# Performance work log

Measured on AMD Instinct MI355X. Metric: run time of the kernel, lower is better.

Reference implementation:

```python
"""Hybrid streaming encoder trunk, one inference step for two request groups.

Each layer is a single mixer sub-layer with DeepNorm post-normalisation:
    x <- LayerNorm(ALPHA * x + W_out(sig(g_A) * y_attn + sig(g_B) * y_gmlp))
where both branches read the same residual stream x through ONE combined input
projection whose columns hold [q | k | v | attn_gate | u | v_gmlp | gmlp_gate | merge_gate_A | merge_gate_B].
  branch A: differential attention (4 heads, two 64-dim softmax maps per head, 128-dim values,
            learned lambda, per-head RMS sub-norm, (1 - lambda_init) scale), rotary on q/k,
            block-causal chunk mask (CHUNK = 64), SiLU gate path, projected to D_MODEL.
  branch B: chunked gMLP spatial gating (chunks of 128 positions, 4 channel groups of 128,
            lower-triangular 128x128 position mixing per group + per-position bias),
            u * (W_s LN(v) + b), SiLU gate path, projected to D_MODEL.

Inputs:
  x_prompt (BATCH, SEQ, D_MODEL), x_sample (DEC_BATCH, DEC_SEQ, D_MODEL)
  cache_k  (DEPTH, DEC_BATCH, PAST_LEN, 2*N_HEADS, HEAD_DIM)   rotated sub-keys of the past frames
  cache_v  (DEPTH, DEC_BATCH, PAST_LEN, N_HEADS, 2*HEAD_DIM)   values of the past frames
  weights stacked over DEPTH.
Outputs (tuple):
  y_prompt        (BATCH, SEQ, D_MODEL)
  y_sample        (DEC_BATCH, DEC_SEQ, D_MODEL)
  new_k_prompt    (DEPTH, BATCH, SEQ, 2*N_HEADS, HEAD_DIM)
  new_v_prompt    (DEPTH, BATCH, SEQ, N_HEADS, 2*HEAD_DIM)
  new_k_sample    (DEPTH, DEC_BATCH, DEC_SEQ, 2*N_HEADS, HEAD_DIM)
  new_v_sample    (DEPTH, DEC_BATCH, DEC_SEQ, N_HEADS, 2*HEAD_DIM)
  new_gv_sample   (DEPTH, DEC_BATCH, DEC_SEQ, GMLP_WIDTH)  normalised gMLP v rows of the open 128-chunk
"""
import math, functools
import jax, jax.numpy as jnp
from jax import lax

D_MODEL = 1024
BATCH = 1
SEQ = 16384
DEPTH = 4
DEC_BATCH = 32
DEC_SEQ = 32
PAST_LEN = 1024

CHUNK = 64
N_HEADS = 4
HEAD_DIM = 64
ATTN_WIDTH = N_HEADS * 2 * HEAD_DIM
GMLP_CHUNK = 128
GMLP_GROUPS = 4
GMLP_WIDTH = 512
GMLP_GROUP_DIM = GMLP_WIDTH // GMLP_GROUPS
ROPE_THETA = 10000.0
Q_BLOCK = 128
ALPHA = (2 * DEPTH) ** 0.25
BETA = (8 * DEPTH) ** -0.25
LN_EPS = 1e-5
SCALE = HEAD_DIM ** -0.5
IN_WIDTH = 4 * ATTN_WIDTH + 3 * GMLP_WIDTH + 2 * D_MODEL
SPLITS = (ATTN_WIDTH, 2 * ATTN_WIDTH, 3 * ATTN_WIDTH, 4 * ATTN_WIDTH,
          4 * ATTN_WIDTH + GMLP_WIDTH, 4 * ATTN_WIDTH + 2 * GMLP_WIDTH,
          4 * ATTN_WIDTH + 3 * GMLP_WIDTH, 4 * ATTN_WIDTH + 3 * GMLP_WIDTH + D_MODEL)


def layernorm(x, g, b):
    xf = x.astype(jnp.float32)
    mu = jnp.mean(xf, -1, keepdims=True)
    var = jnp.mean(jnp.square(xf - mu), -1, keepdims=True)
    return ((xf - mu) * lax.rsqrt(var + LN_EPS) * g.astype(jnp.float32) + b.astype(jnp.float32)).astype(x.dtype)


def rmsnorm(x, g):
    xf = x.astype(jnp.float32)
    return (xf * lax.rsqrt(jnp.mean(jnp.square(xf), -1, keepdims=True) + LN_EPS) * g.astype(jnp.float32)).astype(x.dtype)


def rope(x, pos):
    half = HEAD_DIM // 2
    inv = ROPE_THETA ** (-jnp.arange(half, dtype=jnp.float32) / half)
    ang = pos.astype(jnp.float32)[:, None] * inv[None, :]
    cos = jnp.cos(ang)[None, :, None, :]
    sin = jnp.sin(ang)[None, :, None, :]
    x1 = x[..., :half].astype(jnp.float32)
    x2 = x[..., half:].astype(jnp.float32)
    return jnp.concatenate([x1 * cos - x2 * sin, x2 * cos + x1 * sin], -1).astype(x.dtype)


def diff_combine(s, lam, v):
    n, _, q, l = s.shape
    p = jax.nn.softmax(s, axis=-1).reshape(n, N_HEADS, 2, q, l)
    a = p[:, :, 0] - lam * p[:, :, 1]
    return jnp.einsum("nhqk,nkhe->nqhe", a.astype(v.dtype), v)


def diff_attn_prompt(q, k, v, lam):
    b, s = q.shape[:2]
    nb = s // Q_BLOCK
    qb = q.reshape(b, nb, Q_BLOCK, 2 * N_HEADS, HEAD_DIM).transpose(1, 0, 2, 3, 4)
    k_chunk = jnp.arange(s) // CHUNK

    def block(args):
        qi, i = args
        q_chunk = (i * Q_BLOCK + jnp.arange(Q_BLOCK)) // CHUNK
        mask = k_chunk[None, :] <= q_chunk[:, None]
        sc = jnp.einsum("bqhd,bkhd->bhqk", qi, k).astype(jnp.float32) * SCALE
        sc = jnp.where(mask[None, None], sc, -jnp.inf)
        return diff_combine(sc, lam, v)

    out = lax.map(block, (qb, jnp.arange(nb)))
    return out.transpose(1, 0, 2, 3, 4).reshape(b, s, N_HEADS, 2 * HEAD_DIM)


def diff_attn_sample(q, k, v, lam, ck, cv):
    kk = jnp.concatenate([ck.astype(k.dtype), k], axis=1)
    vv = jnp.concatenate([cv.astype(v.dtype), v], axis=1)
    sc = jnp.einsum("nqhd,nkhd->nhqk", q, kk).astype(jnp.float32) * SCALE
    return diff_combine(sc, lam, vv)


def sgu_prompt(vn, ws, bs):
    b, s, _ = vn.shape
    vc = vn.reshape(b, s // GMLP_CHUNK, GMLP_CHUNK, GMLP_GROUPS, GMLP_GROUP_DIM)
    out = jnp.einsum("gij,bcjgd->bcigd", ws.astype(vn.dtype), vc) + bs.T.astype(vn.dtype)[None, None, :, :, None]
    return out.reshape(b, s, GMLP_WIDTH)


def sgu_sample(vn, ws, bs):
    n, t, _ = vn.shape
    vc = vn.reshape(n, t, GMLP_GROUPS, GMLP_GROUP_DIM)
    out = jnp.einsum("gij,njgd->nigd", ws[:, :t, :t].astype(vn.dtype), vc) + bs[:, :t].T.astype(vn.dtype)[None, :, :, None]
    return out.reshape(n, t, GMLP_WIDTH)


def mixer_layer(x, pos, w_in, w_oa, w_og, w_out, lq1, lk1, lq2, lk2, subln_w,
                sgu_g, sgu_b, ln_g, ln_b, lam_init, attn_fn, sgu_fn):
    n, t, _ = x.shape
    h = x @ w_in
    q, k, va, ga, u, vg, gg, ma, mb = jnp.split(h, SPLITS, axis=-1)
    q = rope(q.reshape(n, t, 2 * N_HEADS, HEAD_DIM), pos)
    k = rope(k.reshape(n, t, 2 * N_HEADS, HEAD_DIM), pos)
    va = va.reshape(n, t, N_HEADS, 2 * HEAD_DIM)
    lam = (jnp.exp(jnp.sum(lq1.astype(jnp.float32) * lk1.astype(jnp.float32)))
           - jnp.exp(jnp.sum(lq2.astype(jnp.float32) * lk2.astype(jnp.float32))) + lam_init)
    o = attn_fn(q, k, va, lam)
    o = rmsnorm(o, subln_w) * (1.0 - lam_init)
    y_a = (o.reshape(n, t, ATTN_WIDTH) * jax.nn.silu(ga)) @ w_oa
    vn = layernorm(vg, sgu_g, sgu_b)
    y_g = (u * sgu_fn(vn) * jax.nn.silu(gg)) @ w_og
    merged = jax.nn.sigmoid(ma) * y_a + jax.nn.sigmoid(mb) * y_g
    x_new = layernorm(ALPHA * x + merged @ w_out, ln_g, ln_b)
    return x_new, k, va, vn


def setup_inputs(seed: int = 0) -> dict:
    key = jax.random.key(seed)
    ks = jax.random.split(key, 20)
    f32 = jnp.float32
    nrm = lambda k, shape: jax.random.normal(k, shape, dtype=f32)
    col_scale = jnp.ones((IN_WIDTH,), f32).at[2 * ATTN_WIDTH:3 * ATTN_WIDTH].set(BETA)
    return {
        "x_prompt": nrm(ks[0], (BATCH, SEQ, D_MODEL)),
        "x_sample": nrm(ks[1], (DEC_BATCH, DEC_SEQ, D_MODEL)),
        "cache_k": nrm(ks[2], (DEPTH, DEC_BATCH, PAST_LEN, 2 * N_HEADS, HEAD_DIM)),
        "cache_v": nrm(ks[3], (DEPTH, DEC_BATCH, PAST_LEN, N_HEADS, 2 * HEAD_DIM)) * BETA,
        "w_in": nrm(ks[4], (DEPTH, D_MODEL, IN_WIDTH)) * D_MODEL ** -0.5 * col_scale,
        "w_oa": nrm(ks[5], (DEPTH, ATTN_WIDTH, D_MODEL)) * ATTN_WIDTH ** -0.5 * BETA,
        "w_og": nrm(ks[6], (DEPTH, GMLP_WIDTH, D_MODEL)) * GMLP_WIDTH ** -0.5 * BETA,
        "w_out": nrm(ks[7], (DEPTH, D_MODEL, D_MODEL)) * D_MODEL ** -0.5 * BETA,
        "lambda_q1": nrm(ks[8], (DEPTH, HEAD_DIM)) * 0.1,
        "lambda_k1": nrm(ks[9], (DEPTH, HEAD_DIM)) * 0.1,
        "lambda_q2": nrm(ks[10], (DEPTH, HEAD_DIM)) * 0.1,
        "lambda_k2": nrm(ks[11], (DEPTH, HEAD_DIM)) * 0.1,
        "subln_w": 1.0 + 0.02 * nrm(ks[12], (DEPTH, 2 * HEAD_DIM)),
        "sgu_ln_g": 1.0 + 0.02 * nrm(ks[13], (DEPTH, GMLP_WIDTH)),
        "sgu_ln_b": 0.02 * nrm(ks[14], (DEPTH, GMLP_WIDTH)),
        "w_s": nrm(ks[15], (DEPTH, GMLP_GROUPS, GMLP_CHUNK, GMLP_CHUNK)) * GMLP_CHUNK ** -0.5,
        "b_s": 1.0 + 0.01 * nrm(ks[16], (DEPTH, GMLP_GROUPS, GMLP_CHUNK)),
        "ln_g": 1.0 + 0.02 * nrm(ks[17], (DEPTH, D_MODEL)),
        "ln_b": 0.02 * nrm(ks[18], (DEPTH, D_MODEL)),
    }


def reference(x_prompt, x_sample, cache_k, cache_v, w_in, w_oa, w_og, w_out,
              lambda_q1, lambda_k1, lambda_q2, lambda_k2, subln_w, sgu_ln_g, sgu_ln_b,
              w_s, b_s, ln_g, ln_b):
    pos_p = jnp.arange(x_prompt.shape[1])
    pos_s = PAST_LEN + jnp.arange(x_sample.shape[1])
    tril = jnp.tril(jnp.ones((GMLP_CHUNK, GMLP_CHUNK), dtype=bool))
    xp, xs = x_prompt, x_sample
    kp_l, vp_l, ks_l, vs_l, gs_l = [], [], [], [], []
    for l in range(DEPTH):
        lam_init = 0.8 - 0.6 * math.exp(-0.3 * l)
        ws_m = jnp.where(tril[None], w_s[l], 0.0)
        shared = (w_in[l], w_oa[l], w_og[l], w_out[l], lambda_q1[l], lambda_k1[l],
                  lambda_q2[l], lambda_k2[l], subln_w[l], sgu_ln_g[l], sgu_ln_b[l],
                  ln_g[l], ln_b[l], lam_init)
        xp, kp, vp, _ = mixer_layer(
            xp, pos_p, *shared, diff_attn_prompt,
            functools.partial(sgu_prompt, ws=ws_m, bs=b_s[l]))
        xs, ksn, vsn, gsn = mixer_layer(
            xs, pos_s, *shared,
            functools.partial(diff_attn_sample, ck=cache_k[l], cv=cache_v[l]),
            functools.partial(sgu_sample, ws=ws_m, bs=b_s[l]))
        kp_l.append(kp); vp_l.append(vp)
        ks_l.append(ksn); vs_l.append(vsn); gs_l.append(gsn)
    new_k_prompt = jnp.stack(kp_l)
    new_v_prompt = jnp.stack(vp_l)
    new_k_sample = jnp.stack(ks_l)
    new_v_sample = jnp.stack(vs_l)
    new_gv_sample = jnp.stack(gs_l)
    return (xp, xs, new_k_prompt, new_v_prompt, new_k_sample, new_v_sample, new_gv_sample)
```

## Files before the change

kernel.hip:

```cpp
#include <hip/hip_runtime.h>
#include <hip/hip_cooperative_groups.h>
#include <cstdio>
namespace cg = cooperative_groups;

#ifndef PROBE_REP
#define PROBE_REP -1
#endif
#ifndef MULTI_LAUNCH
#define MULTI_LAUNCH 0
#endif

#define DI __device__ __forceinline__
typedef unsigned short u16;
typedef __attribute__((ext_vector_type(8))) short bf16x8;
typedef __attribute__((ext_vector_type(4))) short s16x4;
typedef __attribute__((ext_vector_type(16))) float f32x16;
typedef __attribute__((ext_vector_type(2))) float f32x2;
typedef __attribute__((ext_vector_type(2))) __bf16 bf16x2_t;

constexpr int SEQ = 16384, MTOK = 17408, INW = 5632;
constexpr int C_K = 512, C_V = 1024, C_GA = 1536, C_U = 2048, C_VG = 2560, C_GG = 3072, C_MA = 3584, C_MB = 4608;
constexpr size_t OFF_KP = 17825792, OFF_VP = 51380224, OFF_KS = 84934656, OFF_VS = 87031808, OFF_GV = 89128960;
constexpr int SMEM_BYTES = 77824 + 64;
constexpr float ALPHA_RES = 1.681792830507429f;
constexpr float LN_EPS = 1e-5f;

struct Params {
  const float *x_prompt, *x_sample, *cache_k, *cache_v, *w_in, *w_oa, *w_og, *w_out;
  const float *lq1, *lk1, *lq2, *lk2, *subln_w, *sgu_g, *sgu_b, *w_s, *b_s, *ln_g, *ln_b;
  float* out;
  u16 *WinT, *WoaT, *WogT, *WoutT, *Xb, *H, *A1, *A2, *Mg;
  float *Xf, *Xpre, *rope, *lam;
  int* counters;
  unsigned* bar;
  int ph_lo, ph_hi;
};

DI unsigned pk(float a, float b) { f32x2 x = {a, b}; bf16x2_t y = __builtin_convertvector(x, bf16x2_t); return __builtin_bit_cast(unsigned, y); }
DI u16 f2bf(float a) { return (u16)(pk(a, 0.f) & 0xffffu); }
DI float bf2f(u16 h) { return __uint_as_float(((unsigned)h) << 16); }
DI float bflo(unsigned u) { return __uint_as_float(u << 16); }
DI float bfhi(unsigned u) { return __uint_as_float(u & 0xffff0000u); }
DI int tid() { int t = threadIdx.x; asm volatile("" : "+v"(t)); return t; }
DI int crow(int i, int hb) { return (i & 3) + 8 * (i >> 2) + 4 * hb; }
DI float sigmoidf_(float x) { return 1.f / (1.f + __expf(-x)); }
DI float siluf_(float x) { return x / (1.f + __expf(-x)); }
#define MFMA(a, b, c) __builtin_amdgcn_mfma_f32_32x32x16_bf16((a), (b), (c), 0, 0, 0)
typedef __attribute__((address_space(3))) s16x4 lds_s16x4;
typedef __attribute__((address_space(3))) unsigned lds_u32;
DI void glds16(const void* g, unsigned lds_base) {
  unsigned sv;
  asm volatile("s_mov_b32 %0, m0\n\ts_mov_b32 m0, %2\n\ts_nop 0\n\tglobal_load_lds_dwordx4 %1, off\n\ts_mov_b32 m0, %0" : "=&s"(sv) : "v"(g), "s"(lds_base) : "memory");
}
DI unsigned lds_addr(const void* p) { return (unsigned)(size_t)(__attribute__((address_space(3))) const unsigned char*)p; }
DI s16x4 tr_read(const u16* p) { return __builtin_amdgcn_ds_read_tr16_b64_v4i16((lds_s16x4*)p); }
DI bf16x8 cat8(s16x4 lo, s16x4 hi) { return __builtin_shufflevector(lo, hi, 0, 1, 2, 3, 4, 5, 6, 7); }


#define XB_TMO      128
#define XB_XCNT(j)  (256  + 64 * (j))
#define XB_XSUB(j)  (1280 + 64 * (j))
#define XB_XGEN(j)  (2304 + 64 * (j))
#define XB_TOP      3328
#define XB_TOPGEN   3392
#define XCD_BAR_WORDS 3456
#define XB_SPIN_CAP (1u << 24)
#define LAS __attribute__((address_space(3)))
DI unsigned xb_ld(unsigned* p)              { return __hip_atomic_load(p, __ATOMIC_RELAXED, __HIP_MEMORY_SCOPE_AGENT); }
DI unsigned xb_add(unsigned* p, unsigned v) { return __hip_atomic_fetch_add(p, v, __ATOMIC_RELAXED, __HIP_MEMORY_SCOPE_AGENT); }
DI unsigned xb_xcc_id() { return (unsigned)__builtin_amdgcn_s_getreg((3 << 11) | 20) & 0xFu; }
#define XB_SPIN(cond, bar) do { unsigned _sp = 0; while (cond) { __builtin_amdgcn_s_sleep(1); \
    if ((++_sp & 255u) == 0u) { if (xb_ld(&(bar)[XB_TMO])) break; if (_sp > XB_SPIN_CAP) { atomicAdd(&(bar)[XB_TMO], 1u); break; } } } } while (0)
struct XcdBarrier { unsigned* bar; unsigned x; volatile LAS unsigned* st; };
DI XcdBarrier xcd_barrier_post(unsigned* bar, volatile LAS unsigned* st) {
  XcdBarrier b; b.bar = bar; b.x = xb_xcc_id(); b.st = st;
  if (threadIdx.x == 0) (void)xb_add(&bar[XB_XCNT(b.x)], 1u);
  return b;
}
DI void xcd_barrier_complete(unsigned* bar, unsigned x, unsigned& nloc, unsigned& nx) {
  const unsigned G = gridDim.x * gridDim.y * gridDim.z;
  unsigned sum, cnt, mine, sp = 0u;
  for (;;) {
    sum = 0u; cnt = 0u; mine = 0u;
#pragma unroll
    for (unsigned j = 0; j < 16; ++j) { const unsigned c = xb_ld(&bar[XB_XCNT(j)]); sum += c; cnt += (c > 0u) ? 1u : 0u; mine = (j == x) ? c : mine; }
    if (sum == G) break;
    __builtin_amdgcn_s_sleep(1);
    if ((++sp & 255u) == 0u) { if (xb_ld(&bar[XB_TMO])) break; if (sp > XB_SPIN_CAP) { atomicAdd(&bar[XB_TMO], 1u); break; } }
  }
  nloc = mine > 0u ? mine : 1u; nx = cnt > 0u ? cnt : 1u;
}
DI void xcd_barrier(const XcdBarrier& b) {
  asm volatile("s_waitcnt vmcnt(0)" ::: "memory");
  __syncthreads();
  if (threadIdx.x == 0) {
    unsigned* bar = b.bar;
    __builtin_amdgcn_s_waitcnt(0);
    unsigned nloc = b.st[0], nx = b.st[1];
    if (nloc == 0u) { xcd_barrier_complete(bar, b.x, nloc, nx); b.st[0] = nloc; b.st[1] = nx; }
    const unsigned old = xb_add(&bar[XB_XSUB(b.x)], 1u);
    const unsigned gen = old / nloc;
    if (old + 1u == (gen + 1u) * nloc) {
      __builtin_amdgcn_fence(__ATOMIC_RELEASE, "agent");
      asm volatile("s_waitcnt vmcnt(0)" ::: "memory");
      const unsigned og = xb_add(&bar[XB_TOP], 1u);
      const unsigned tg = og / nx;
      if (og + 1u == (tg + 1u) * nx) xb_add(&bar[XB_TOPGEN], 1u);
      else XB_SPIN(xb_ld(&bar[XB_TOPGEN]) == tg, bar);
      __builtin_amdgcn_fence(__ATOMIC_ACQUIRE, "agent");
      xb_add(&bar[XB_XGEN(b.x)], 1u);
      asm volatile("s_waitcnt vmcnt(0)" ::: "memory");
    } else {
      XB_SPIN(xb_ld(&bar[XB_XGEN(b.x)]) == gen, bar);
      __builtin_amdgcn_fence(__ATOMIC_ACQUIRE, "agent");
      asm volatile("s_waitcnt vmcnt(0)" ::: "memory");
    }
  }
  __syncthreads();
}

DI void gemm_core(const u16* __restrict__ A, int lda, const u16* __restrict__ Bt, int ldb, int K,
                  f32x16 (&acc)[2][2], unsigned char* smem) {
  const int t = tid(), l = t & 63, w = t >> 6, wm = w >> 1, wn = w & 1, hb = l >> 5, r = l & 31;
  const int grow = w * 8 + (l >> 3);
  const int gch = (l & 7) ^ ((grow >> 1) & 7);
  const u16* ag = A + (size_t)grow * lda + gch * 8;
  const u16* bg = Bt + (size_t)grow * ldb + gch * 8;
  const unsigned lbase = __builtin_amdgcn_readfirstlane(lds_addr(smem) + w * 1024);
#define GM_STAGE(BUF, KO)                                                                                        \
  {                                                                                                              \
    const unsigned sa_ = lbase + (BUF) * 32768;                                                                  \
    _Pragma("unroll") for (int i = 0; i < 4; ++i) {                                                              \
      glds16(ag + (size_t)(32 * i) * lda + (KO), sa_ + i * 4096);                                                \
      glds16(bg + (size_t)(32 * i) * ldb + (KO), sa_ + 16384 + i * 4096);                                        \
    }                                                                                                            \
// ... 169 lines not shown
      w0[0] = f0.x; w0[1] = f0.y; w0[2] = f0.z; w0[3] = f0.w;
      w0[16 * 65 + 0] = f1.x; w0[16 * 65 + 1] = f1.y; w0[16 * 65 + 2] = f1.z; w0[16 * 65 + 3] = f1.w;
      w0[32 * 65 + 0] = f2.x; w0[32 * 65 + 1] = f2.y; w0[32 * 65 + 2] = f2.z; w0[32 * 65 + 3] = f2.w;
      w0[48 * 65 + 0] = f3.x; w0[48 * 65 + 1] = f3.y; w0[48 * 65 + 2] = f3.z; w0[48 * 65 + 3] = f3.w;
      __syncthreads();
      const int jn = j + gridDim.x;
      if (jn < 7680) { TR_DECODE(jn) TR_LOAD() }
      unsigned o0 = pk(tile[(tkseg + 0) * 65 + tn], tile[(tkseg + 1) * 65 + tn]), o1 = pk(tile[(tkseg + 2) * 65 + tn], tile[(tkseg + 3) * 65 + tn]);
      unsigned o2 = pk(tile[(tkseg + 4) * 65 + tn], tile[(tkseg + 5) * 65 + tn]), o3 = pk(tile[(tkseg + 6) * 65 + tn], tile[(tkseg + 7) * 65 + tn]);
      unsigned o4 = pk(tile[(tkseg + 8) * 65 + tn], tile[(tkseg + 9) * 65 + tn]), o5 = pk(tile[(tkseg + 10) * 65 + tn], tile[(tkseg + 11) * 65 + tn]);
      unsigned o6 = pk(tile[(tkseg + 12) * 65 + tn], tile[(tkseg + 13) * 65 + tn]), o7 = pk(tile[(tkseg + 14) * 65 + tn], tile[(tkseg + 15) * 65 + tn]);
      *(uint4*)d = make_uint4(o0, o1, o2, o3);
      *(uint4*)(d + 8) = make_uint4(o4, o5, o6, o7);
    }
  }
  const int gt = blockIdx.x * 256 + t, gs = gridDim.x * 256;
  for (int idx = gt; idx < MTOK * 128; idx += gs) {
    const int row = idx >> 7, c8 = (idx & 127) * 8;
    const float* src = row < SEQ ? p.x_prompt + (size_t)row * 1024 + c8 : p.x_sample + (size_t)(row - SEQ) * 1024 + c8;
    const float4 a = *(const float4*)src, b = *(const float4*)(src + 4);
    *(uint4*)(p.Xb + (size_t)row * 1024 + c8) = make_uint4(pk(a.x, a.y), pk(a.z, a.w), pk(b.x, b.y), pk(b.z, b.w));
  }
  for (int idx = gt; idx < SEQ * 32; idx += gs) {
    const int pos = idx >> 5, j = idx & 31;
    const float inv = ROPE_INV[j];
    const float ang = (float)pos * inv;
    double rev = (double)ang * 0.15915494309189535;
    rev -= rint(rev);
    const float rf = (float)rev;
    p.rope[2 * idx] = __builtin_amdgcn_cosf(rf);
    p.rope[2 * idx + 1] = __builtin_amdgcn_sinf(rf);
  }
}

constexpr int CW_STRIDE = 260;
DI void phaseA_tile(const Params& p, int layer, int mt, int nt, unsigned char* smem) {
  f32x16 acc[2][4];
#pragma unroll
  for (int a = 0; a < 2; ++a)
#pragma unroll
    for (int b = 0; b < 4; ++b)
#pragma unroll
      for (int i = 0; i < 16; ++i) acc[a][b][i] = 0.f;
  gemm_core_wide(p.Xb + (size_t)mt * 128 * 1024, 1024, p.WinT + ((size_t)layer * 5632 + nt * 256) * 1024, 1024, 1024, acc, smem);
  const int t = tid(), l = t & 63, w = t >> 6, wm = w >> 1, wn = w & 1, hb = l >> 5, r = l & 31;
  const int n0 = nt * 256, seg = n0 >> 9;
  const bool samp = mt >= 128;
  float* ct = (float*)smem;
#pragma unroll
  for (int h = 0; h < 2; ++h) {
    __syncthreads();
    if (wm == h) {
      float* base = ct + (4 * hb) * CW_STRIDE + wn * 128 + r;
#pragma unroll
      for (int tm = 0; tm < 2; ++tm)
#pragma unroll
        for (int tn = 0; tn < 4; ++tn)
#pragma unroll
          for (int i = 0; i < 16; ++i) base[(tm * 32 + (i & 3) + 8 * (i >> 2)) * CW_STRIDE + tn * 32] = acc[tm][tn][i];
    }
    __syncthreads();
    if (seg <= 1) {
      const int j = t & 15, head = j >> 2, c8 = (j & 3) * 8;
#pragma unroll
      for (int i = 0; i < 4; ++i) {
        const int rl = (t >> 4) + 16 * i;
        const int row = mt * 128 + h * 64 + rl;
        const int pos = samp ? 1024 + ((row - SEQ) & 31) : row;
        const float* cp = ct + rl * CW_STRIDE + head * 64 + c8;
        const float4 xa0 = *(const float4*)cp, xa1 = *(const float4*)(cp + 4);
        const float4 xb0 = *(const float4*)(cp + 32), xb1 = *(const float4*)(cp + 36);
        const float4* rp = (const float4*)(p.rope + ((size_t)pos * 32 + c8) * 2);
        const float4 r0 = rp[0], r1 = rp[1], r2 = rp[2], r3 = rp[3];
        float4 ya0, ya1, yb0, yb1;
        ya0.x = xa0.x * r0.x - xb0.x * r0.y; yb0.x = xb0.x * r0.x + xa0.x * r0.y;
        ya0.y = xa0.y * r0.z - xb0.y * r0.w; yb0.y = xb0.y * r0.z + xa0.y * r0.w;
        ya0.z = xa0.z * r1.x - xb0.z * r1.y; yb0.z = xb0.z * r1.x + xa0.z * r1.y;
        ya0.w = xa0.w * r1.z - xb0.w * r1.w; yb0.w = xb0.w * r1.z + xa0.w * r1.w;
        ya1.x = xa1.x * r2.x - xb1.x * r2.y; yb1.x = xb1.x * r2.x + xa1.x * r2.y;
        ya1.y = xa1.y * r2.z - xb1.y * r2.w; yb1.y = xb1.y * r2.z + xa1.y * r2.w;
        ya1.z = xa1.z * r3.x - xb1.z * r3.y; yb1.z = xb1.z * r3.x + xa1.z * r3.y;
        ya1.w = xa1.w * r3.z - xb1.w * r3.w; yb1.w = xb1.w * r3.z + xa1.w * r3.w;
        const int col = n0 + head * 64 + c8;
        u16* hp = p.H + (size_t)row * INW + col;
        if (seg == 0) {
          const float qs = 0.125f * 1.4426950408889634f;
          *(uint4*)hp = make_uint4(pk(ya0.x * qs, ya0.y * qs), pk(ya0.z * qs, ya0.w * qs), pk(ya1.x * qs, ya1.y * qs), pk(ya1.z * qs, ya1.w * qs));
          *(uint4*)(hp + 32) = make_uint4(pk(yb0.x * qs, yb0.y * qs), pk(yb0.z * qs, yb0.w * qs), pk(yb1.x * qs, yb1.y * qs), pk(yb1.z * qs, yb1.w * qs));
        } else {
          *(uint4*)hp = pack8(ya0, ya1);
          *(uint4*)(hp + 32) = pack8(yb0, yb1);
        }
        if (seg == 1) {
          float* o = samp ? p.out + OFF_KS + ((size_t)layer * 1024 + (row - SEQ)) * 512 + (col - C_K)
                          : p.out + OFF_KP + ((size_t)layer * SEQ + row) * 512 + (col - C_K);
          nt_store4(o, ya0); nt_store4(o + 4, ya1); nt_store4(o + 32, yb0); nt_store4(o + 36, yb1);
        }
      }
    } else {
      const int c8 = (t & 31) * 8;
#pragma unroll
      for (int i = 0; i < 8; ++i) {
        const int rl = (t >> 5) + 8 * i;
        const int row = mt * 128 + h * 64 + rl;
        const float* cp = ct + rl * CW_STRIDE + c8;
        const float4 v0 = *(const float4*)cp, v1 = *(const float4*)(cp + 4);
        const int col = n0 + c8;
        *(uint4*)(p.H + (size_t)row * INW + col) = pack8(v0, v1);
        if (seg == 2) {
          float* o = samp ? p.out + OFF_VS + ((size_t)layer * 1024 + (row - SEQ)) * 512 + (col - C_V)
                          : p.out + OFF_VP + ((size_t)layer * SEQ + row) * 512 + (col - C_V);
          nt_store4(o, v0); nt_store4(o + 4, v1);
        }
      }
    }
  }
}

constexpr int KS_STRIDE = 72;
constexpr int VS_STRIDE = 160;
constexpr int ST_K = 2 * 64 * KS_STRIDE;
constexpr int ST_BYTES = ST_K * 2 + 64 * VS_STRIDE * 2;

#define LOADV(D0, D1, D2, D3, G)                                                             \
  {                                                                                          \
    const u16* vk_ = vp + ((G) * 16) * VROW;                                                 \
    D0 = cat8(tr_read(vk_ + vo0), tr_read(vk_ + 8 * VROW + vo0));                            \
    D1 = cat8(tr_read(vk_ + vo1), tr_read(vk_ + 8 * VROW + vo1));                            \
    D2 = cat8(tr_read(vk_ + vo2), tr_read(vk_ + 8 * VROW + vo2));                            \
    D3 = cat8(tr_read(vk_ + vo3), tr_read(vk_ + 8 * VROW + vo3));                            \
  }
#define PACKP(S, U) __builtin_bit_cast(bf16x8, make_uint4(pk(S[8 * (U) + 0], S[8 * (U) + 1]), pk(S[8 * (U) + 2], S[8 * (U) + 3]), pk(S[8 * (U) + 4], S[8 * (U) + 5]), pk(S[8 * (U) + 6], S[8 * (U) + 7])))
#define PVMFMA(D0, D1, D2, D3, PB) { O[0] = MFMA(D0, PB, O[0]); O[1] = MFMA(D1, PB, O[1]); O[2] = MFMA(D2, PB, O[2]); O[3] = MFMA(D3, PB, O[3]); }
template <bool SWZ>
DI void attn_compute(const u16* Kb, const u16* Vb, const bf16x8 (&qf)[4], f32x16 (&O)[4], f32x16& Mneg, float& m_run, float& l_run, bool two, int s) {
  const int l = tid() & 63, hb = l >> 5, r = l & 31;
  f32x16 S0, S1;
  constexpr int KROW = SWZ ? 64 : KS_STRIDE, VROW = SWZ ? 128 : VS_STRIDE;
  const int q4 = (l & 15) >> 2, p4 = l & 3, blk = (l >> 4) & 1;
  const int ksw = SWZ ? ((r >> 1) & 7) : 0;
  const u16* kp = Kb + (s * 64 + r) * KROW;
  const int ko0 = ((0 + hb) ^ ksw) * 8, ko1 = ((2 + hb) ^ ksw) * 8, ko2 = ((4 + hb) ^ ksw) * 8, ko3 = ((6 + hb) ^ ksw) * 8;
  const u16* vp = Vb + (4 * hb + q4) * VROW + blk * 16 + p4 * 4;
  const int vsw = SWZ ? q4 : 0;
  const int vo0 = (0 ^ vsw) * 32, vo1 = (1 ^ vsw) * 32, vo2 = (2 ^ vsw) * 32, vo3 = (3 ^ vsw) * 32;
  bf16x8 ka0, ka1, ka2, ka3, kb0, kb1, kb2, kb3, va0, va1, va2, va3, vb0, vb1, vb2, vb3;
  ka0 = *(const bf16x8*)(kp + ko0); ka1 = *(const bf16x8*)(kp + ko1); ka2 = *(const bf16x8*)(kp + ko2); ka3 = *(const bf16x8*)(kp + ko3);
  if (two) {
    kb0 = *(const bf16x8*)(kp + 32 * KROW + ko0); kb1 = *(const bf16x8*)(kp + 32 * KROW + ko1);
    kb2 = *(const bf16x8*)(kp + 32 * KROW + ko2); kb3 = *(const bf16x8*)(kp + 32 * KROW + ko3);
  }
  LOADV(va0, va1, va2, va3, 0)
  __builtin_amdgcn_sched_barrier(0);
  S0 = MFMA(ka0, qf[0], Mneg); S0 = MFMA(ka1, qf[1], S0); S0 = MFMA(ka2, qf[2], S0); S0 = MFMA(ka3, qf[3], S0);
  if (two) { S1 = MFMA(kb0, qf[0], Mneg); S1 = MFMA(kb1, qf[1], S1); S1 = MFMA(kb2, qf[2], S1); S1 = MFMA(kb3, qf[3], S1); }
  float ls = 0.f;
#pragma unroll
  for (int i = 0; i < 16; ++i) { S0[i] = __builtin_amdgcn_exp2f(S0[i]); ls += S0[i]; }
  if (two) {
#pragma unroll
    for (int i = 0; i < 16; ++i) { S1[i] = __builtin_amdgcn_exp2f(S1[i]); ls += S1[i]; }
  }
  if (__any(!(ls <= 4194304.f))) {
    bf16x8 ra0 = *(const bf16x8*)(kp + ko0), ra1 = *(const bf16x8*)(kp + ko1), ra2 = *(const bf16x8*)(kp + ko2), ra3 = *(const bf16x8*)(kp + ko3);
#pragma unroll
    for (int i = 0; i < 16; ++i) { S0[i] = 0.f; S1[i] = 0.f; }
    S0 = MFMA(ra0, qf[0], S0); S0 = MFMA(ra1, qf[1], S0); S0 = MFMA(ra2, qf[2], S0); S0 = MFMA(ra3, qf[3], S0);
    if (two) {
      ra0 = *(const bf16x8*)(kp + 32 * KROW + ko0); ra1 = *(const bf16x8*)(kp + 32 * KROW + ko1);
      ra2 = *(const bf16x8*)(kp + 32 * KROW + ko2); ra3 = *(const bf16x8*)(kp + 32 * KROW + ko3);
      S1 = MFMA(ra0, qf[0], S1); S1 = MFMA(ra1, qf[1], S1); S1 = MFMA(ra2, qf[2], S1); S1 = MFMA(ra3, qf[3], S1);
    }
    float mx = S0[0];
#pragma unroll
    for (int i = 1; i < 16; ++i) mx = fmaxf(mx, S0[i]);
    if (two) {
#pragma unroll
      for (int i = 0; i < 16; ++i) mx = fmaxf(mx, S1[i]);
    }
    mx = fmaxf(mx, __shfl_xor(mx, 32));
    const float m_new = fmaxf(m_run, mx);
    const float alpha = __builtin_amdgcn_exp2f(m_run - m_new);
    m_run = m_new;
#pragma unroll
    for (int i = 0; i < 16; ++i) Mneg[i] = -m_new;
    l_run *= alpha;
#pragma unroll
    for (int dt = 0; dt < 4; ++dt)
#pragma unroll
      for (int i = 0; i < 16; ++i) O[dt][i] *= alpha;
    ls = 0.f;
#pragma unroll
    for (int i = 0; i < 16; ++i) { S0[i] = __builtin_amdgcn_exp2f(S0[i] - m_new); ls += S0[i]; }
    if (two) {
#pragma unroll
      for (int i = 0; i < 16; ++i) { S1[i] = __builtin_amdgcn_exp2f(S1[i] - m_new); ls += S1[i]; }
    }
  }
  l_run += ls;
  {
    const bf16x8 pb0 = PACKP(S0, 0);
    __builtin_amdgcn_sched_barrier(0);
    LOADV(vb0, vb1, vb2, vb3, 1)
    __builtin_amdgcn_sched_barrier(0);
    PVMFMA(va0, va1, va2, va3, pb0)
    const bf16x8 pb1 = PACKP(S0, 1);
    __builtin_amdgcn_sched_barrier(0);
    if (two) LOADV(va0, va1, va2, va3, 2)
    __builtin_amdgcn_sched_barrier(0);
    PVMFMA(vb0, vb1, vb2, vb3, pb1)
    if (two) {
      const bf16x8 pb2 = PACKP(S1, 0);
      __builtin_amdgcn_sched_barrier(0);
      LOADV(vb0, vb1, vb2, vb3, 3)
      __builtin_amdgcn_sched_barrier(0);
      PVMFMA(va0, va1, va2, va3, pb2)
      const bf16x8 pb3 = PACKP(S1, 1);
      __builtin_amdgcn_sched_barrier(0);
      PVMFMA(vb0, vb1, vb2, vb3, pb3)
    }
  }
}

template <bool SAMPLE>
DI void attn_item(const Params& p, int layer, int a, int h, unsigned char* smem) {
  const int t = tid(), l = t & 63, w = t >> 6, rg = w & 1, s = w >> 1, hb = l >> 5, r = l & 31;
  const int hh = 2 * h + s;
  const int qrow0 = SAMPLE ? SEQ + a * 32 : a * 64 + rg * 32;
  const bool active = SAMPLE ? (rg == 0) : true;
  const u16* H = p.H;
  bf16x8 qf[4];
  {
    const u16* qp = H + (size_t)(qrow0 + r) * INW + hh * 64 + hb * 8;
#pragma unroll
    for (int ks = 0; ks < 4; ++ks) qf[ks] = *(const bf16x8*)(qp + ks * 16);
  }
  f32x16 O[4];
#pragma unroll
  for (int dt = 0; dt < 4; ++dt)
#pragma unroll
    for (int i = 0; i < 16; ++i) O[dt][i] = 0.f;
  float m_run = -1e30f, l_run = 0.f;
  f32x16 Mneg;
#pragma unroll
  for (int i = 0; i < 16; ++i) Mneg[i] = 1e30f;
  u16* sm = (u16*)smem;

  __syncthreads();
  if (!SAMPLE) {
    const int ntiles = a + 1;
    const u16* kg = H + C_K + (2 * h) * 64;
    const u16* vg = H + C_V + h * 128;
    const int krow = w * 8 + (l >> 3);
    const u16* kq = kg + (size_t)krow * INW + ((l & 7) ^ ((krow >> 1) & 7)) * 8;
    const int vrow = w * 4 + (l >> 4);
    const u16* vq = vg + (size_t)vrow * INW + ((l & 15) ^ (((l >> 4) & 3) << 2)) * 8;
    const unsigned lb = __builtin_amdgcn_readfirstlane(lds_addr(smem) + w * 1024);
#define ATT_STAGE(BUF, KT)                                                                                \
    {                                                                                                     \
      const unsigned sb_ = lb + (BUF) * 32768;                                                            \
      const u16* k_ = kq + (size_t)(KT) * 64 * INW;                                                       \
      const u16* v_ = vq + (size_t)(KT) * 64 * INW;                                                       \
      glds16(k_, sb_); glds16(k_ + (size_t)32 * INW, sb_ + 4096);                                         \
      glds16(k_ + 64, sb_ + 8192); glds16(k_ + (size_t)32 * INW + 64, sb_ + 12288);                       \
      glds16(v_, sb_ + 16384); glds16(v_ + (size_t)16 * INW, sb_ + 16384 + 4096);                         \
      glds16(v_ + (size_t)32 * INW, sb_ + 16384 + 8192); glds16(v_ + (size_t)48 * INW, sb_ + 16384 + 12288); \
    }
    ATT_STAGE(0, 0)
    asm volatile("s_waitcnt vmcnt(0)" ::: "memory");
    __syncthreads();
    for (int kt = 0; kt < ntiles; ++kt) {
      const int buf = kt & 1;
      if (kt + 1 < ntiles) ATT_STAGE(buf ^ 1, kt + 1)
      __builtin_amdgcn_sched_barrier(0);
      const u16* kb = sm + buf * 16384;
      attn_compute<true>(kb, kb + 8192, qf, O, Mneg, m_run, l_run, true, s);
      asm volatile("s_waitcnt vmcnt(0)" ::: "memory");
      __syncthreads();
    }
  } else {
    const float* ck = p.cache_k + ((size_t)(layer * 32 + a) * 1024) * 512 + (2 * h) * 64;
    const float* cv = p.cache_v + ((size_t)(layer * 32 + a) * 1024) * 512 + h * 128;
    for (int j = 0; j < 9; ++j) {
      for (int g = 0; g < 2; ++g) {
        const int kt = 2 * j + g;
        u16* kb = sm + g * (ST_BYTES / 2);
        u16* vb = kb + ST_K;
        if (kt < 16) {
#pragma unroll
          for (int i = 0; i < 8; ++i) {
            const int cc = t + 256 * i;
            const int sh = cc >> 10, key = (cc >> 4) & 63, ch = cc & 15;
            const float4 v = *(const float4*)(ck + (size_t)(kt * 64 + key) * 512 + sh * 64 + ch * 4);
            *(uint2*)(kb + (sh * 64 + key) * KS_STRIDE + ch * 4) = make_uint2(pk(v.x, v.y), pk(v.z, v.w));
            const int vkey = cc >> 5, vch = cc & 31;
            const float4 u = *(const float4*)(cv + (size_t)(kt * 64 + vkey) * 512 + vch * 4);
            *(uint2*)(vb + vkey * VS_STRIDE + vch * 4) = make_uint2(pk(u.x, u.y), pk(u.z, u.w));
          }
        } else if (kt == 16) {
          const u16* kg = H + (size_t)(SEQ + a * 32) * INW + C_K + (2 * h) * 64;
          const u16* vg = H + (size_t)(SEQ + a * 32) * INW + C_V + h * 128;
#pragma unroll
          for (int i = 0; i < 2; ++i) {
            const int cc = t + 256 * i;
            const int sh = cc >> 8, key = (cc >> 3) & 31, ch = cc & 7;
            *(uint4*)(kb + (sh * 64 + key) * KS_STRIDE + ch * 8) = *(const uint4*)(kg + (size_t)key * INW + sh * 64 + ch * 8);
            const int vkey = cc >> 4, vch = cc & 15;
            *(uint4*)(vb + vkey * VS_STRIDE + vch * 8) = *(const uint4*)(vg + (size_t)vkey * INW + vch * 8);
          }
        }
      }
      __syncthreads();
      {
        const int kt = 2 * j + rg;
        const u16* kb = sm + rg * (ST_BYTES / 2);
        if (kt <= 16) attn_compute<false>(kb, kb + ST_K, qf, O, Mneg, m_run, l_run, kt < 16, s);
      }
      __syncthreads();
    }
    float* mgO = (float*)smem;
    float* mgML = (float*)(smem + 32768);
    if (rg == 1) {
#pragma unroll
      for (int dt = 0; dt < 4; ++dt)
#pragma unroll
        for (int i = 0; i < 16; ++i) mgO[(s * 128 + dt * 32 + crow(i, hb)) * 32 + r] = O[dt][i];
      mgML[(s * 64 + l) * 2] = m_run; mgML[(s * 64 + l) * 2 + 1] = l_run;
    }
    __syncthreads();
    if (rg == 0) {
      const float m1 = mgML[(s * 64 + l) * 2], l1 = mgML[(s * 64 + l) * 2 + 1];
      const float mm = fmaxf(m_run, m1);
      const float a0 = __builtin_amdgcn_exp2f(m_run - mm), a1 = __builtin_amdgcn_exp2f(m1 - mm);
#pragma unroll
      for (int dt = 0; dt < 4; ++dt)
#pragma unroll
        for (int i = 0; i < 16; ++i) O[dt][i] = O[dt][i] * a0 + mgO[(s * 128 + dt * 32 + crow(i, hb)) * 32 + r] * a1;
      l_run = l_run * a0 + l1 * a1;
      m_run = mm;
    }
    __syncthreads();
  }
  const int te = tid(), le = te & 63, re = le & 31, hbe = le >> 5, rge = (te >> 6) & 1, se = te >> 7;
  const bool acte = SAMPLE ? (rge == 0) : true;
  float lt = l_run + __shfl_xor(l_run, 32);
  const float inv_l = 1.f / lt;
  float* ex = (float*)smem;
  if (se == 1 && acte) {
#pragma unroll
    for (int dt = 0; dt < 4; ++dt)
#pragma unroll
      for (int i = 0; i < 16; ++i) ex[(rge * 128 + dt * 32 + crow(i, hbe)) * 32 + re] = O[dt][i] * inv_l;
  }
  __syncthreads();
  if (se == 0 && acte) {
    const float lam = __hip_atomic_load(p.lam + layer, __ATOMIC_RELAXED, __HIP_MEMORY_SCOPE_AGENT);
    const float li = __hip_atomic_load(p.lam + 4 + layer, __ATOMIC_RELAXED, __HIP_MEMORY_SCOPE_AGENT);
    float ss = 0.f;
#pragma unroll
    for (int dt = 0; dt < 4; ++dt)
#pragma unroll
      for (int i = 0; i < 16; ++i) {
        const float o = O[dt][i] * inv_l - lam * ex[(rge * 128 + dt * 32 + crow(i, hbe)) * 32 + re];
        O[dt][i] = o; ss += o * o;
      }
    ss += __shfl_xor(ss, 32);
    const float rs = rsqrtf(ss * (1.f / 128.f) + LN_EPS) * (1.f - li);
    const int row = (SAMPLE ? SEQ + a * 32 : a * 64 + rge * 32) + re;
    const u16* gp = H + (size_t)row * INW + C_GA + h * 128;
    u16* op = p.A1 + (size_t)row * 512 + h * 128;
    const float* sw = p.subln_w + layer * 128;
#pragma unroll
    for (int dt = 0; dt < 4; ++dt)
#pragma unroll
      for (int g4 = 0; g4 < 4; ++g4) {
        const int d = dt * 32 + 8 * g4 + 4 * hbe;
        const uint2 gv = *(const uint2*)(gp + d);
        const float4 wv = *(const float4*)(sw + d);
        const float y0 = O[dt][4 * g4 + 0] * rs * wv.x * siluf_(bflo(gv.x));
        const float y1 = O[dt][4 * g4 + 1] * rs * wv.y * siluf_(bfhi(gv.x));
        const float y2 = O[dt][4 * g4 + 2] * rs * wv.z * siluf_(bflo(gv.y));
        const float y3 = O[dt][4 * g4 + 3] * rs * wv.w * siluf_(bfhi(gv.y));
        *(uint2*)(op + d) = make_uint2(pk(y0, y1), pk(y2, y3));
      }
  }
}

DI void sgu_item(const Params& p, int layer, int chunk, int g, unsigned char* smem) {
  const int t = tid(), l = t & 63, w = t >> 6, wm = w >> 1, wn = w & 1, hb = l >> 5, r = l & 31;
  const int m0 = chunk * 128;
  const bool samp = chunk >= 128;
// ... 238 lines not shown
    for (int o = 32; o >= 1; o >>= 1) s1 += __shfl_xor(s1, o);
    const float mean = s1 * (1.f / 1024.f);
    float s2 = 0.f;
#pragma unroll
    for (int i = 0; i < 4; ++i) {
      v[i].x -= mean; v[i].y -= mean; v[i].z -= mean; v[i].w -= mean;
      s2 += v[i].x * v[i].x + v[i].y * v[i].y + v[i].z * v[i].z + v[i].w * v[i].w;
    }
#pragma unroll
    for (int o = 32; o >= 1; o >>= 1) s2 += __shfl_xor(s2, o);
    const float rstd = rsqrtf(s2 * (1.f / 1024.f) + LN_EPS);
#pragma unroll
    for (int i = 0; i < 4; ++i) {
      const int c = i * 256 + l * 4;
      const float4 gv = *(const float4*)(g + c), bv = *(const float4*)(b + c);
      const float y0 = v[i].x * rstd * gv.x + bv.x, y1 = v[i].y * rstd * gv.y + bv.y;
      const float y2 = v[i].z * rstd * gv.z + bv.z, y3 = v[i].w * rstd * gv.w + bv.w;
      *(float4*)(dstf + (size_t)row * 1024 + c) = make_float4(y0, y1, y2, y3);
      if (layer < 3) *(uint2*)(p.Xb + (size_t)row * 1024 + c) = make_uint2(pk(y0, y1), pk(y2, y3));
    }
  }
}

__global__ void __launch_bounds__(256, 2) fwd_megakernel(Params p) {
  __shared__ __attribute__((aligned(16))) unsigned char smem[SMEM_BYTES];
  __shared__ uint4 xb_words;
  cg::grid_group grid = cg::this_grid();
  if (threadIdx.x == 0) xb_words = make_uint4(0u, 0u, 0u, 0u);
  __syncthreads();
  XcdBarrier xb = xcd_barrier_post(p.bar, (volatile LAS unsigned*)&xb_words);
  for (int ph = p.ph_lo; ph < p.ph_hi; ++ph) {
    if (ph == 0) {
      phase0(p, smem);
    } else {
      const int layer = (ph - 1) / 5, sub = (ph - 1) % 5;
      const int nrep = (sub == PROBE_REP || (PROBE_REP == 6 && sub >= 2)) ? 2 : 1;
      for (int rep = 0; rep < nrep; ++rep) {
        if (rep) xcd_barrier(xb);
        if (sub == 0) {
          for (int tix = blockIdx.x; tix < 136 * 22; tix += gridDim.x) phaseA_tile(p, layer, tix / 22, tix % 22, smem);
        } else if (sub == 1) {
          phaseB(p, layer + 4 * rep, smem);
        } else if (sub == 2) {
          for (int tix = blockIdx.x; tix < 136 * 8; tix += gridDim.x) phaseC1_tile(p, layer, tix >> 3, tix & 7, smem);
        } else if (sub == 3) {
          for (int tix = blockIdx.x; tix < 136 * 8; tix += gridDim.x) phaseC2_tile(p, layer, tix >> 3, tix & 7, smem);
        } else {
          phaseLN(p, layer);
        }
      }
    }
    if (PROBE_REP == 5 && ph + 1 < p.ph_hi) xcd_barrier(xb);
    if (ph + 1 < p.ph_hi) { if (p.ph_hi < 0) grid.sync(); else xcd_barrier(xb); }
  }
}

extern "C" void kernel_launch(void* const* d_in, const int* in_sizes, int n_in, void* d_out, int out_size, void* d_ws, size_t ws_size, hipStream_t stream) {
  static int grid_blocks = 0;
  if (!grid_blocks) {
    int dev = 0, cus = 0, per_cu = 0;
    hipGetDevice(&dev);
    hipDeviceGetAttribute(&cus, hipDeviceAttributeMultiprocessorCount, dev);
    hipOccupancyMaxActiveBlocksPerMultiprocessor(&per_cu, fwd_megakernel, 256, 0);
    if (per_cu < 1) per_cu = 1;
    if (per_cu > 2) per_cu = 2;
    grid_blocks = cus * per_cu;
  }
  Params p{};
  const float** ins = (const float**)&p;
  for (int i = 0; i < 19; ++i) ins[i] = (const float*)d_in[i];
  p.out = (float*)d_out;
  unsigned char* ws = (unsigned char*)d_ws;
  size_t off = 0;
  auto take = [&](size_t bytes) { unsigned char* q = ws + off; off += (bytes + 255) & ~(size_t)255; return q; };
  p.WinT = (u16*)take((size_t)4 * 5632 * 1024 * 2);
  p.WoaT = (u16*)take((size_t)4 * 1024 * 512 * 2);
  p.WogT = (u16*)take((size_t)4 * 1024 * 512 * 2);
  p.WoutT = (u16*)take((size_t)4 * 1024 * 1024 * 2);
  p.Xb = (u16*)take((size_t)MTOK * 1024 * 2);
  p.H = (u16*)take((size_t)MTOK * INW * 2);
  p.A1 = (u16*)take((size_t)MTOK * 512 * 2);
  p.A2 = (u16*)take((size_t)MTOK * 512 * 2);
  p.Mg = (u16*)take((size_t)MTOK * 1024 * 2);
  p.Xf = (float*)take((size_t)MTOK * 1024 * 4);
  p.Xpre = (float*)take((size_t)MTOK * 1024 * 4);
  p.rope = (float*)take((size_t)SEQ * 32 * 2 * 4);
  p.lam = (float*)take(256);
  p.counters = (int*)take(256);
  p.bar = (unsigned*)take(XCD_BAR_WORDS * 4);
  hipMemsetAsync(p.bar, 0, XCD_BAR_WORDS * 4, stream);
#if MULTI_LAUNCH
  for (int ph = 0; ph < 21; ++ph) {
    p.ph_lo = ph; p.ph_hi = ph + 1;
    hipLaunchKernelGGL(fwd_megakernel, dim3(grid_blocks), dim3(256), 0, stream, p);
  }
#else
  p.ph_lo = 0; p.ph_hi = 21;
  void* args[] = {&p};
  hipError_t e = hipLaunchCooperativeKernel((void*)fwd_megakernel, dim3(grid_blocks), dim3(256), args, 0, stream);
  if (e != hipSuccess) fprintf(stderr, "cooperative launch failed: %s (grid %d)\n", hipGetErrorString(e), grid_blocks);
#endif
}
```

Measured before the change: 4.377 ms.

## Store K and V in per-head contiguous buffers and use scalar-base LDS loads

The projection epilogue now writes rotated K and V columns into separate head-major buffers (Kc, Vc) with a 128-element row stride, instead of into the wide H matrix with stride INW. The attention loaders read from these compact buffers using a scalar base plus a 32-bit vector offset for global_load_lds, which cuts address arithmetic and gives denser memory access. Sigmoid and SiLU also switch to the hardware reciprocal. The cost is two extra workspace buffers, and any other reader that still expects K/V in H would now see stale data.

After: 4.321 ms. No clear change (-1.3%).

```diff
diff --git a/kernel.hip b/kernel.hip
--- a/kernel.hip
+++ b/kernel.hip
@@ -29,7 +29,7 @@
   const float *x_prompt, *x_sample, *cache_k, *cache_v, *w_in, *w_oa, *w_og, *w_out;
   const float *lq1, *lk1, *lq2, *lk2, *subln_w, *sgu_g, *sgu_b, *w_s, *b_s, *ln_g, *ln_b;
   float* out;
-  u16 *WinT, *WoaT, *WogT, *WoutT, *Xb, *H, *A1, *A2, *Mg;
+  u16 *WinT, *WoaT, *WogT, *WoutT, *Xb, *H, *A1, *A2, *Mg, *Kc, *Vc;
   float *Xf, *Xpre, *rope, *lam;
   int* counters;
   unsigned* bar;
@@ -43,14 +43,18 @@
 DI float bfhi(unsigned u) { return __uint_as_float(u & 0xffff0000u); }
 DI int tid() { int t = threadIdx.x; asm volatile("" : "+v"(t)); return t; }
 DI int crow(int i, int hb) { return (i & 3) + 8 * (i >> 2) + 4 * hb; }
-DI float sigmoidf_(float x) { return 1.f / (1.f + __expf(-x)); }
-DI float siluf_(float x) { return x / (1.f + __expf(-x)); }
+DI float sigmoidf_(float x) { return __builtin_amdgcn_rcpf(1.f + __expf(-x)); }
+DI float siluf_(float x) { return x * __builtin_amdgcn_rcpf(1.f + __expf(-x)); }
 #define MFMA(a, b, c) __builtin_amdgcn_mfma_f32_32x32x16_bf16((a), (b), (c), 0, 0, 0)
 typedef __attribute__((address_space(3))) s16x4 lds_s16x4;
 typedef __attribute__((address_space(3))) unsigned lds_u32;
 DI void glds16(const void* g, unsigned lds_base) {
   unsigned sv;
   asm volatile("s_mov_b32 %0, m0\n\ts_mov_b32 m0, %2\n\ts_nop 0\n\tglobal_load_lds_dwordx4 %1, off\n\ts_mov_b32 m0, %0" : "=&s"(sv) : "v"(g), "s"(lds_base) : "memory");
+}
+DI void glds16s(const void* sbase, unsigned voff, unsigned lds_base) {
+  unsigned sv;
+  asm volatile("s_mov_b32 %0, m0\n\ts_mov_b32 m0, %3\n\ts_nop 0\n\tglobal_load_lds_dwordx4 %1, %2\n\ts_mov_b32 m0, %0" : "=&s"(sv) : "v"(voff), "s"(sbase), "s"(lds_base) : "memory");
 }
 DI unsigned lds_addr(const void* p) { return (unsigned)(size_t)(__attribute__((address_space(3))) const unsigned char*)p; }
 DI s16x4 tr_read(const u16* p) { return __builtin_amdgcn_ds_read_tr16_b64_v4i16((lds_s16x4*)p); }
@@ -386,7 +390,7 @@
         ya1.z = xa1.z * r3.x - xb1.z * r3.y; yb1.z = xb1.z * r3.x + xa1.z * r3.y;
         ya1.w = xa1.w * r3.z - xb1.w * r3.w; yb1.w = xb1.w * r3.z + xa1.w * r3.w;
         const int col = n0 + head * 64 + c8;
-        u16* hp = p.H + (size_t)row * INW + col;
+        u16* hp = seg == 1 ? p.Kc + ((size_t)((col - C_K) >> 7) * MTOK + row) * 128 + ((col - C_K) & 127) : p.H + (size_t)row * INW + col;
         if (seg == 0) {
           const float qs = 0.125f * 1.4426950408889634f;
           *(uint4*)hp = make_uint4(pk(ya0.x * qs, ya0.y * qs), pk(ya0.z * qs, ya0.w * qs), pk(ya1.x * qs, ya1.y * qs), pk(ya1.z * qs, ya1.w * qs));
@@ -410,7 +414,8 @@
         const float* cp = ct + rl * CW_STRIDE + c8;
         const float4 v0 = *(const float4*)cp, v1 = *(const float4*)(cp + 4);
         const int col = n0 + c8;
-        *(uint4*)(p.H + (size_t)row * INW + col) = pack8(v0, v1);
+        if (seg == 2) *(uint4*)(p.Vc + ((size_t)((col - C_V) >> 7) * MTOK + row) * 128 + ((col - C_V) & 127)) = pack8(v0, v1);
+        else *(uint4*)(p.H + (size_t)row * INW + col) = pack8(v0, v1);
         if (seg == 2) {
           float* o = samp ? p.out + OFF_VS + ((size_t)layer * 1024 + (row - SEQ)) * 512 + (col - C_V)
                           : p.out + OFF_VP + ((size_t)layer * SEQ + row) * 512 + (col - C_V);
@@ -553,22 +558,22 @@
   __syncthreads();
   if (!SAMPLE) {
     const int ntiles = a + 1;
-    const u16* kg = H + C_K + (2 * h) * 64;
-    const u16* vg = H + C_V + h * 128;
+    const u16* kg = p.Kc + (size_t)h * MTOK * 128;
+    const u16* vg = p.Vc + (size_t)h * MTOK * 128;
     const int krow = w * 8 + (l >> 3);
-    const u16* kq = kg + (size_t)krow * INW + ((l & 7) ^ ((krow >> 1) & 7)) * 8;
+    const unsigned kqo = (unsigned)(krow * 128 + ((l & 7) ^ ((krow >> 1) & 7)) * 8) * 2u;
     const int vrow = w * 4 + (l >> 4);
-    const u16* vq = vg + (size_t)vrow * INW + ((l & 15) ^ (((l >> 4) & 3) << 2)) * 8;
+    const unsigned vqo = (unsigned)(vrow * 128 + ((l & 15) ^ (((l >> 4) & 3) << 2)) * 8) * 2u;
     const unsigned lb = __builtin_amdgcn_readfirstlane(lds_addr(smem) + w * 1024);
 #define ATT_STAGE(BUF, KT)                                                                                \
     {                                                                                                     \
       const unsigned sb_ = lb + (BUF) * 32768;                                                            \
-      const u16* k_ = kq + (size_t)(KT) * 64 * INW;                                                       \
-      const u16* v_ = vq + (size_t)(KT) * 64 * INW;                                                       \
-      glds16(k_, sb_); glds16(k_ + (size_t)32 * INW, sb_ + 4096);                                         \
-      glds16(k_ + 64, sb_ + 8192); glds16(k_ + (size_t)32 * INW + 64, sb_ + 12288);                       \
-      glds16(v_, sb_ + 16384); glds16(v_ + (size_t)16 * INW, sb_ + 16384 + 4096);                         \
-      glds16(v_ + (size_t)32 * INW, sb_ + 16384 + 8192); glds16(v_ + (size_t)48 * INW, sb_ + 16384 + 12288); \
+      const unsigned ko_ = kqo + (unsigned)(KT) * (64u * 128u * 2u);                                      \
+      const unsigned vo_ = vqo + (unsigned)(KT) * (64u * 128u * 2u);                                      \
+      glds16s(kg, ko_, sb_); glds16s(kg, ko_ + 32u * 256u, sb_ + 4096);                                   \
+      glds16s(kg, ko_ + 128u, sb_ + 8192); glds16s(kg, ko_ + 32u * 256u + 128u, sb_ + 12288);             \
+      glds16s(vg, vo_, sb_ + 16384); glds16s(vg, vo_ + 16u * 256u, sb_ + 16384 + 4096);                   \
+      glds16s(vg, vo_ + 32u * 256u, sb_ + 16384 + 8192); glds16s(vg, vo_ + 48u * 256u, sb_ + 16384 + 12288); \
     }
     ATT_STAGE(0, 0)
     asm volatile("s_waitcnt vmcnt(0)" ::: "memory");
@@ -602,15 +607,15 @@
             *(uint2*)(vb + vkey * VS_STRIDE + vch * 4) = make_uint2(pk(u.x, u.y), pk(u.z, u.w));
           }
         } else if (kt == 16) {
-          const u16* kg = H + (size_t)(SEQ + a * 32) * INW + C_K + (2 * h) * 64;
-          const u16* vg = H + (size_t)(SEQ + a * 32) * INW + C_V + h * 128;
+          const u16* kg = p.Kc + ((size_t)h * MTOK + SEQ + a * 32) * 128;
+          const u16* vg = p.Vc + ((size_t)h * MTOK + SEQ + a * 32) * 128;
 #pragma unroll
           for (int i = 0; i < 2; ++i) {
             const int cc = t + 256 * i;
             const int sh = cc >> 8, key = (cc >> 3) & 31, ch = cc & 7;
-            *(uint4*)(kb + (sh * 64 + key) * KS_STRIDE + ch * 8) = *(const uint4*)(kg + (size_t)key * INW + sh * 64 + ch * 8);
+            *(uint4*)(kb + (sh * 64 + key) * KS_STRIDE + ch * 8) = *(const uint4*)(kg + (size_t)key * 128 + sh * 64 + ch * 8);
             const int vkey = cc >> 4, vch = cc & 15;
-            *(uint4*)(vb + vkey * VS_STRIDE + vch * 8) = *(const uint4*)(vg + (size_t)vkey * INW + vch * 8);
+            *(uint4*)(vb + vkey * VS_STRIDE + vch * 8) = *(const uint4*)(vg + (size_t)vkey * 128 + vch * 8);
           }
         }
       }
@@ -1015,6 +1020,8 @@
   p.A1 = (u16*)take((size_t)MTOK * 512 * 2);
   p.A2 = (u16*)take((size_t)MTOK * 512 * 2);
   p.Mg = (u16*)take((size_t)MTOK * 1024 * 2);
+  p.Kc = (u16*)take((size_t)4 * MTOK * 128 * 2);
+  p.Vc = (u16*)take((size_t)4 * MTOK * 128 * 2);
   p.Xf = (float*)take((size_t)MTOK * 1024 * 4);
   p.Xpre = (float*)take((size_t)MTOK * 1024 * 4);
   p.rope = (float*)take((size_t)SEQ * 32 * 2 * 4);
```
